# Kernel tuning notes

Hardware: AMD Instinct MI355X
Metric: run time of the kernel (lower is better)

## Reference

```python
import jax, jax.numpy as jnp
from jax import lax

D_MODEL = 1024
BATCH = 4
SEQ = 8192
DEPTH = 1
DEC_BATCH = 16
DEC_SEQ = 32
PAST_LEN = 2048

CHUNK = 64
EPS = 1e-6
ROPE_BASE = 10000.0
H_RET = 4
W_RET = D_MODEL // 2
DH_RET = W_RET // H_RET
H_ML = 4
W_ML = D_MODEL // 2
DH_ML = W_ML // H_ML
CONV_W = 4
PEER_HEADS = 8
N_KEYS = 128
N_EXPERTS = N_KEYS * N_KEYS
PEER_TOPK = 16
PEER_DQ = 256
PEER_DQ_HALF = PEER_DQ // 2
PEER_BLOCK = 256
D_PLE = 256
N_IN = 4 * W_RET + 3 * W_ML + 2 * H_ML + 2 * D_MODEL


def rmsnorm(x, g):
    xf = x.astype(jnp.float32)
    y = xf * lax.rsqrt(jnp.mean(xf * xf, axis=-1, keepdims=True) + EPS)
    return (y * g.astype(jnp.float32)).astype(x.dtype)


def head_rmsnorm(y, g):
    B, T, H, d = y.shape
    y = y * lax.rsqrt(jnp.mean(y * y, axis=-1, keepdims=True) + EPS)
    return y.reshape(B, T, H * d) * g.astype(jnp.float32)


def rope(x, pos):
    half = x.shape[-1] // 2
    inv = ROPE_BASE ** (-jnp.arange(half, dtype=jnp.float32) / half)
    ang = pos.astype(jnp.float32)[:, None] * inv[None, :]
    cos = jnp.cos(ang)[None, :, None, :]
    sin = jnp.sin(ang)[None, :, None, :]
    x1, x2 = x[..., :half], x[..., half:]
    return jnp.concatenate([x1 * cos - x2 * sin, x1 * sin + x2 * cos], axis=-1)


def split_cols(z):
    sizes = (W_RET, W_RET, W_RET, W_RET, W_ML, W_ML, W_ML, H_ML, H_ML, D_MODEL, D_MODEL)
    out = []
    off = 0
    for s in sizes:
        out.append(z[..., off:off + s])
        off += s
    return out


def causal_conv(x, buf, w, b):
    T = x.shape[1]
    xp = jnp.concatenate([buf, x], axis=1)
    y = b + xp[:, 0:T] * w[0]
    for j in range(1, CONV_W):
        y = y + xp[:, j:j + T] * w[j]
    return y, xp[:, T:]


def retention_chunkwise(q, k, v, s0):
    B, T, H, dk = q.shape
    dv = v.shape[-1]
    L = min(CHUNK, T)
    nc = T // L
    to_c = lambda t: t.reshape(B, nc, L, H, t.shape[-1]).transpose(0, 3, 1, 2, 4)
    q, k, v = to_c(q), to_c(k), to_c(v)
    lg = jnp.log1p(-jnp.exp2(-5.0 - jnp.arange(H, dtype=jnp.float32)))
    idx = jnp.arange(L, dtype=jnp.float32)
    diff = idx[:, None] - idx[None, :]
    dmask = jnp.where(diff >= 0, jnp.exp(lg[:, None, None] * jnp.maximum(diff, 0.0)), 0.0)
    scores = jnp.einsum('bhcid,bhcsd->bhcis', q, k) * dmask[None, :, None]
    o = jnp.einsum('bhcis,bhcse->bhcie', scores, v)
    w_end = jnp.exp(lg[:, None] * (L - 1 - idx)[None, :])
    ds = jnp.einsum('bhcsd,bhcse->bhcde', k * w_end[None, :, None, :, None], v)
    g_chunk = jnp.exp(lg * L)[None, :, None, None]

    def step(s, ds_c):
        return g_chunk * s + ds_c, s

    s_fin, s_prev = lax.scan(step, s0, jnp.moveaxis(ds, 2, 0))
    s_prev = jnp.moveaxis(s_prev, 0, 2)
    w_read = jnp.exp(lg[:, None] * (idx + 1.0)[None, :])
    o = o + jnp.einsum('bhcid,bhcde->bhcie', q * w_read[None, :, None, :, None], s_prev)
    return o.transpose(0, 2, 3, 1, 4).reshape(B, T, H, dv), s_fin


def mlstm_chunkwise(q, k, v, ig, fg, c0, n0, m0):
    B, T, H, dk = q.shape
    L = min(CHUNK, T)
    nc = T // L
    to_c = lambda t: t.reshape(B, nc, L, H, t.shape[-1]).transpose(1, 0, 3, 2, 4)
    to_cg = lambda t: t.reshape(B, nc, L, H).transpose(1, 0, 3, 2)
    causal = jnp.tril(jnp.ones((L, L), dtype=bool))

    def step(carry, xs):
        c, n, m = carry
        qc, kc, vc, ic, lfc = xs
        F = jnp.cumsum(lfc, axis=-1)
        log_d = jnp.where(causal, ic[..., None, :] + F[..., :, None] - F[..., None, :], -jnp.inf)
        inter = m[..., None] + F
        m_t = jnp.maximum(inter, jnp.max(log_d, axis=-1))
        dw = jnp.exp(log_d - m_t[..., None])
        a = jnp.exp(inter - m_t)
        s = jnp.einsum('bhid,bhsd->bhis', qc, kc) * dw
        num = jnp.einsum('bhis,bhse->bhie', s, vc) + a[..., None] * jnp.einsum('bhid,bhde->bhie', qc, c)
        den = jnp.sum(s, axis=-1) + a * jnp.einsum('bhid,bhd->bhi', qc, n)
        hc = num / jnp.maximum(jnp.abs(den), jnp.exp(-m_t))[..., None]
        m_new = m_t[..., -1]
        w_end = jnp.exp(ic + F[..., -1:] - F - m_new[..., None])
        a_end = jnp.exp(m + F[..., -1] - m_new)
        kw = kc * w_end[..., None]
        c_new = a_end[..., None, None] * c + jnp.einsum('bhsd,bhse->bhde', kw, vc)
        n_new = a_end[..., None] * n + jnp.sum(kw, axis=-2)
        return (c_new, n_new, m_new), hc

    logf = jax.nn.log_sigmoid(fg)
    (c, n, m), h = lax.scan(step, (c0, n0, m0), (to_c(q), to_c(k), to_c(v), to_cg(ig), to_cg(logf)))
    h = h.transpose(1, 0, 3, 2, 4).reshape(B, T, H, -1)
    return h, c, n, m


def peer_ffn(h, w_pq, peer_keys, peer_u, peer_v):
    B, T, D = h.shape
    n = B * T
    nb = -(-n // PEER_BLOCK)
    flat = jnp.pad(h.reshape(n, D), ((0, nb * PEER_BLOCK - n), (0, 0)))

    def one_block(xb):
        q = (xb @ w_pq).reshape(PEER_BLOCK, PEER_HEADS, 2, PEER_DQ_HALF)
        s = jnp.einsum('tnhd,nhkd->tnhk', q, peer_keys).astype(jnp.float32)
        s1, i1 = lax.top_k(s[:, :, 0], PEER_TOPK)
        s2, i2 = lax.top_k(s[:, :, 1], PEER_TOPK)
        cand = (s1[..., :, None] + s2[..., None, :]).reshape(PEER_BLOCK, PEER_HEADS, PEER_TOPK * PEER_TOPK)
        sc, ci = lax.top_k(cand, PEER_TOPK)
        e = (jnp.take_along_axis(i1, ci // PEER_TOPK, axis=-1) * N_KEYS
             + jnp.take_along_axis(i2, ci % PEER_TOPK, axis=-1))
        g = jax.nn.softmax(sc, axis=-1)
        act = jax.nn.gelu(jnp.einsum('td,tnkd->tnk', xb, peer_u[e]).astype(jnp.float32), approximate=False)
        return jnp.einsum('tnk,tnkd->td', (g * act).astype(xb.dtype), peer_v[e])

    out = lax.map(one_block, flat.reshape(nb, PEER_BLOCK, D))
    return out.reshape(nb * PEER_BLOCK, D)[:n].reshape(B, T, D)


def hybrid_layer(x, p, pos, s_ret, c_ml, n_ml, m_ml, conv_buf,
                 g_mix, w_in, g_ret_gn, w_mq, w_mk, conv_w, conv_b, b_i, b_f, g_ml_gn, w_skip,
                 w_up_r, w_up_m, w_out, g_ffn, w_pq, peer_keys, peer_u, peer_v, g_ple, w_pg, w_ple):
    B, T, _ = x.shape
    f32 = jnp.float32
    dt = x.dtype
    h = rmsnorm(x, g_mix)
    z = h @ w_in
    q_r, k_r, v_r, gt_r, xm, v_m, o_m, i_m, f_m, gate_r, gate_m = split_cols(z)
    heads = lambda t, H: t.astype(f32).reshape(B, T, H, -1)
    q_r = rope(heads(q_r, H_RET), pos)
    k_r = rope(heads(k_r, H_RET), pos) * (DH_RET ** -0.5)
    o_ret, s_ret_new = retention_chunkwise(q_r, k_r, heads(v_r, H_RET), s_ret.astype(f32))
    y_r = jax.nn.silu(gt_r.astype(f32)) * head_rmsnorm(o_ret, g_ret_gn)
    xc, conv_new = causal_conv(xm, conv_buf.astype(dt), conv_w, conv_b)
    c = jax.nn.silu(xc.astype(f32))
    ch = c.reshape(B, T, H_ML, DH_ML)
    q_m = jnp.einsum('bthd,hde->bthe', ch, w_mq.astype(f32))
    k_m = jnp.einsum('bthd,hde->bthe', ch, w_mk.astype(f32)) * (DH_ML ** -0.5)
    ig = i_m.astype(f32) + b_i.astype(f32)
    fg = f_m.astype(f32) + b_f.astype(f32)
    h_m, c_new, n_new, m_new = mlstm_chunkwise(q_m, k_m, heads(v_m, H_ML), ig, fg,
                                               c_ml.astype(f32), n_ml.astype(f32), m_ml.astype(f32))
    y_m = jax.nn.sigmoid(o_m.astype(f32)) * (head_rmsnorm(h_m, g_ml_gn) + w_skip.astype(f32) * c)
    merged = (jax.nn.sigmoid(gate_r) * (y_r.astype(dt) @ w_up_r)
              + jax.nn.sigmoid(gate_m) * (y_m.astype(dt) @ w_up_m))
    x = x + merged @ w_out
    x = x + peer_ffn(rmsnorm(x, g_ffn), w_pq, peer_keys, peer_u, peer_v)
    x = x + (p @ w_ple) * jax.nn.sigmoid(rmsnorm(x, g_ple) @ w_pg)
    return x, s_ret_new, c_new, n_new, m_new, conv_new


def setup_inputs(seed: int = 0) -> dict:
    key = jax.random.key(seed)
    ks = jax.random.split(key, 32)
    f32 = jnp.float32
    nrm = lambda k, shape, scale: scale * jax.random.normal(k, shape, f32)
    gain = lambda k, shape: 1.0 + 0.05 * jax.random.normal(k, shape, f32)
    return {
        "x_prompt": nrm(ks[0], (BATCH, SEQ, D_MODEL), 1.0),
        "x_sample": nrm(ks[1], (DEC_BATCH, DEC_SEQ, D_MODEL), 1.0),
        "p_prompt": nrm(ks[2], (DEPTH, BATCH, SEQ, D_PLE), 1.0),
        "p_sample": nrm(ks[3], (DEPTH, DEC_BATCH, DEC_SEQ, D_PLE), 1.0),
        "state_ret": nrm(ks[4], (DEPTH, DEC_BATCH, H_RET, DH_RET, DH_RET), 0.5),
        "state_mlstm_C": nrm(ks[5], (DEPTH, DEC_BATCH, H_ML, DH_ML, DH_ML), 0.3),
        "state_mlstm_n": nrm(ks[6], (DEPTH, DEC_BATCH, H_ML, DH_ML), 0.3),
        "state_mlstm_m": nrm(ks[7], (DEPTH, DEC_BATCH, H_ML), 1.0),
        "state_conv": nrm(ks[8], (DEPTH, DEC_BATCH, CONV_W - 1, W_ML), 1.0),
        "g_mix": gain(ks[9], (DEPTH, D_MODEL)),
        "w_in": nrm(ks[10], (DEPTH, D_MODEL, N_IN), D_MODEL ** -0.5),
        "g_ret_gn": gain(ks[11], (DEPTH, W_RET)),
        "w_mq": nrm(ks[12], (DEPTH, H_ML, DH_ML, DH_ML), DH_ML ** -0.5),
        "w_mk": nrm(ks[13], (DEPTH, H_ML, DH_ML, DH_ML), DH_ML ** -0.5),
        "conv_w": nrm(ks[14], (DEPTH, CONV_W, W_ML), CONV_W ** -0.5),
        "conv_b": nrm(ks[15], (DEPTH, W_ML), 0.02),
        "b_i": nrm(ks[16], (DEPTH, H_ML), 0.1),
        "b_f": jnp.linspace(3.0, 6.0, H_ML, dtype=f32)[None, :] + nrm(ks[17], (DEPTH, H_ML), 0.1),
        "g_ml_gn": gain(ks[18], (DEPTH, W_ML)),
        "w_skip": gain(ks[19], (DEPTH, W_ML)),
        "w_up_r": nrm(ks[20], (DEPTH, W_RET, D_MODEL), W_RET ** -0.5),
        "w_up_m": nrm(ks[21], (DEPTH, W_ML, D_MODEL), W_ML ** -0.5),
        "w_out": nrm(ks[22], (DEPTH, D_MODEL, D_MODEL), D_MODEL ** -0.5),
        "g_ffn": gain(ks[23], (DEPTH, D_MODEL)),
        "w_pq": nrm(ks[24], (DEPTH, D_MODEL, PEER_HEADS * PEER_DQ), D_MODEL ** -0.5),
        "peer_keys": nrm(ks[25], (DEPTH, PEER_HEADS, 2, N_KEYS, PEER_DQ_HALF), PEER_DQ_HALF ** -0.5),
        "peer_u": nrm(ks[26], (DEPTH, N_EXPERTS, D_MODEL), D_MODEL ** -0.5),
        "peer_v": nrm(ks[27], (DEPTH, N_EXPERTS, D_MODEL), 0.1),
        "g_ple": gain(ks[28], (DEPTH, D_MODEL)),
        "w_pg": nrm(ks[29], (DEPTH, D_MODEL, D_MODEL), D_MODEL ** -0.5),
        "w_ple": nrm(ks[30], (DEPTH, D_PLE, D_MODEL), D_PLE ** -0.5),
        "g_final": gain(ks[31], (D_MODEL,)),
    }


def reference(x_prompt, x_sample, p_prompt, p_sample, state_ret, state_mlstm_C, state_mlstm_n,
# ... rest of the reference not shown
```

## Files before the change

### kernel.hip

```cpp
#include <hip/hip_runtime.h>
#include <hip/hip_cooperative_groups.h>
#include <cstdio>
namespace cg = cooperative_groups;

typedef unsigned short bfu;
typedef __attribute__((ext_vector_type(8))) short bf16x8;
typedef __attribute__((ext_vector_type(16))) float f32x16;

#define MT 33280
#define MP 32768
#define NTHREADS 256
#define EPS 1e-6f

struct Params {
  const float *xp, *xs, *pp, *ps, *st_ret, *st_C, *st_n, *st_m, *st_conv, *g_mix, *w_in, *g_ret_gn, *w_mq,
      *w_mk, *conv_w, *conv_b, *b_i, *b_f, *g_ml_gn, *w_skip, *w_up_r, *w_up_m, *w_out, *g_ffn, *w_pq,
      *peer_keys, *peer_u, *peer_v, *g_ple, *w_pg, *w_ple, *g_final;
  float* out;
  char* ws;
};

constexpr size_t O_WT_IN = 0;
constexpr size_t O_WT_UPR = O_WT_IN + 5632ull * 1024 * 2;
constexpr size_t O_WT_UPM = O_WT_UPR + 1024ull * 512 * 2;
// ... 101 lines not shown
__device__ __forceinline__ unsigned xb_add(unsigned* p, unsigned v) { return __hip_atomic_fetch_add(p, v, __ATOMIC_RELAXED, __HIP_MEMORY_SCOPE_AGENT); }
__device__ __forceinline__ unsigned xb_xcc_id() { return (unsigned)__builtin_amdgcn_s_getreg((3 << 11) | 20) & 0xFu; }
#define XB_SPIN(cond, bar) do { unsigned _sp = 0; while (cond) { __builtin_amdgcn_s_sleep(1); \
    if ((++_sp & 255u) == 0u) { if (xb_ld(&(bar)[XB_TMO])) break; if (_sp > XB_SPIN_CAP) { atomicAdd(&(bar)[XB_TMO], 1u); break; } } } } while (0)
struct XcdBarrier { unsigned* bar; unsigned x; volatile LAS unsigned* st; };
__device__ __forceinline__ XcdBarrier xcd_barrier_post(unsigned* bar, volatile LAS unsigned* st) {
  XcdBarrier b; b.bar = bar; b.x = xb_xcc_id(); b.st = st;
  if (threadIdx.x == 0) (void)xb_add(&bar[XB_XCNT(b.x)], 1u);
  return b;
}
__device__ __forceinline__ void xcd_barrier_complete(unsigned* bar, unsigned x, unsigned& nloc, unsigned& nx) {
  const unsigned G = gridDim.x * gridDim.y * gridDim.z;
  unsigned sum, cnt, mine, sp = 0u;
  for (;;) {
    sum = 0u; cnt = 0u; mine = 0u;
#pragma unroll
    for (unsigned j = 0; j < 16; ++j) { const unsigned c = xb_ld(&bar[XB_XCNT(j)]); sum += c; cnt += (c > 0u) ? 1u : 0u; mine = (j == x) ? c : mine; }
    if (sum == G) break;
    __builtin_amdgcn_s_sleep(1);
    if ((++sp & 255u) == 0u) { if (xb_ld(&bar[XB_TMO])) break; if (sp > XB_SPIN_CAP) { atomicAdd(&bar[XB_TMO], 1u); break; } }
  }
  nloc = mine > 0u ? mine : 1u; nx = cnt > 0u ? cnt : 1u;
}
__device__ __forceinline__ void xcd_barrier(const XcdBarrier& b) {
  asm volatile("s_waitcnt vmcnt(0)" ::: "memory");
  __syncthreads();
  if (threadIdx.x == 0) {
    unsigned* bar = b.bar;
    __builtin_amdgcn_s_waitcnt(0);
    unsigned nloc = b.st[0], nx = b.st[1];
    if (nloc == 0u) { xcd_barrier_complete(bar, b.x, nloc, nx); b.st[0] = nloc; b.st[1] = nx; }
    const unsigned old = xb_add(&bar[XB_XSUB(b.x)], 1u);
    const unsigned gen = old / nloc;
    if (old + 1u == (gen + 1u) * nloc) {
      __builtin_amdgcn_fence(__ATOMIC_RELEASE, "agent");
      asm volatile("s_waitcnt vmcnt(0)" ::: "memory");
      const unsigned og = xb_add(&bar[XB_TOP], 1u);
      const unsigned tg = og / nx;
      if (og + 1u == (tg + 1u) * nx) xb_add(&bar[XB_TOPGEN], 1u);
      else XB_SPIN(xb_ld(&bar[XB_TOPGEN]) == tg, bar);
      __builtin_amdgcn_fence(__ATOMIC_ACQUIRE, "agent");
      xb_add(&bar[XB_XGEN(b.x)], 1u);
      asm volatile("s_waitcnt vmcnt(0)" ::: "memory");
    } else {
      XB_SPIN(xb_ld(&bar[XB_XGEN(b.x)]) == gen, bar);
      __builtin_amdgcn_fence(__ATOMIC_ACQUIRE, "agent");
      asm volatile("s_waitcnt vmcnt(0)" ::: "memory");
    }
  }
  __syncthreads();
}

__device__ __forceinline__ void gemm_acc(f32x16 (&acc)[2][2], const bfu* __restrict__ A, int lda,
                                         const bfu* __restrict__ Bt, int ldb, int K, bfu* sA, bfu*  ) {
  const int tid = threadIdx.x, lane = tid & 63, w = tid >> 6, wm = w & 1, wn = w >> 1;
  const int lr = tid >> 3;
  const int kc = ((tid & 7) ^ ((tid >> 4) & 7)) * 8;
  const bfu* Ap = A + (size_t)lr * lda + kc;
  const bfu* Bp = Bt + (size_t)lr * ldb + kc;
  const size_t a32 = (size_t)32 * lda, b32 = (size_t)32 * ldb;
  char* sbase = (char*)sA;
  char* ldst = sbase + tid * 16;
#define GISSUE(stage, k)                                                                                       \
  _Pragma("unroll") for (int i_ = 0; i_ < 4; ++i_) {                                                           \
    __builtin_amdgcn_global_load_lds((const unsigned*)(Ap + i_ * a32 + (k)),                                   \
                                     (LAS unsigned*)(ldst + (stage) * 32768 + i_ * 4096), 16, 0, 0);           \
    __builtin_amdgcn_global_load_lds((const unsigned*)(Bp + i_ * b32 + (k)),                                   \
                                     (LAS unsigned*)(ldst + (stage) * 32768 + 16384 + i_ * 4096), 16, 0, 0);   \
  }
  const int sw = (lane >> 1) & 7, hh = lane >> 5;
  const int rowA = (wm * 64 + (lane & 31)) * 128, rowB = (wn * 32 + (lane & 31)) * 128;
  __syncthreads();
  GISSUE(0, 0)
  int cur = 0;
  for (int k0 = 0; k0 < K; k0 += 64) {
    asm volatile("s_waitcnt vmcnt(0)" ::: "memory");
    __syncthreads();
    if (k0 + 64 < K) { GISSUE(cur ^ 1, k0 + 64) }
    const char* cA = sbase + cur * 32768;
    const char* cB = cA + 16384;
    __builtin_amdgcn_s_setprio(1);
#pragma unroll
    for (int ks = 0; ks < 4; ++ks) {
      const int pos = ((2 * ks + hh) ^ sw) * 16;
      bf16x8 af[2], bfr[2];
#pragma unroll
      for (int mi = 0; mi < 2; ++mi) af[mi] = *(const bf16x8*)(cA + rowA + mi * 32 * 128 + pos);
#pragma unroll
      for (int ni = 0; ni < 2; ++ni) bfr[ni] = *(const bf16x8*)(cB + rowB + ni * 64 * 128 + pos);
#pragma unroll
      for (int mi = 0; mi < 2; ++mi)
#pragma unroll
        for (int ni = 0; ni < 2; ++ni)
          acc[mi][ni] = __builtin_amdgcn_mfma_f32_32x32x16_bf16(af[mi], bfr[ni], acc[mi][ni], 0, 0, 0);
    }
    __builtin_amdgcn_s_setprio(0);
    cur ^= 1;
  }
}
#define gemm_acc1 gemm_acc
__device__ __forceinline__ void zero_acc(f32x16 (&acc)[2][2]) {
#pragma unroll
  for (int a = 0; a < 2; ++a)
#pragma unroll
    for (int b = 0; b < 2; ++b)
#pragma unroll
      for (int i = 0; i < 16; ++i) acc[a][b][i] = 0.f;
}
#define EPI_BEGIN                                                      \
  const int e_lane = threadIdx.x & 63, e_w = threadIdx.x >> 6;         \
  const int e_wm = e_w & 1, e_wn = e_w >> 1;                            \
  const int cl = e_wn * 32 + (e_lane & 31);                             \
  _Pragma("unroll") for (int mi = 0; mi < 2; ++mi)                      \
  _Pragma("unroll") for (int q = 0; q < 4; ++q) {                       \
    const int r0 = e_wm * 64 + mi * 32 + q * 8 + 4 * (e_lane >> 5);
#define EPI_END }

#define ST_LD 136
#define ST32_LD 132
__device__ __forceinline__ void copyout_bf16(const bfu* sT, bfu* dst, int ld) {
  const int tid = threadIdx.x;
#pragma unroll
  for (int i = 0; i < 8; ++i) {
    int id = tid + i * 256, row = id >> 4, c8 = (id & 15) * 8;
    *(uint4*)(dst + (size_t)row * ld + c8) = *(const uint4*)(sT + row * ST_LD + c8);
  }
}
__device__ __forceinline__ void stage_rm(bfu* sT, const f32x16 (&acc)[2][2], float sc) {
  EPI_BEGIN
#pragma unroll
    for (int j = 0; j < 4; ++j) {
      sT[(r0 + j) * ST_LD + cl] = f2bf(acc[mi][0][q * 4 + j] * sc);
      sT[(r0 + j) * ST_LD + cl + 64] = f2bf(acc[mi][1][q * 4 + j] * sc);
    }
  EPI_END
}

__device__ __forceinline__ void tile_map(int L, int nM, int nN, int& pm, int& pn) {
  const int nwg = nM * nN;
  const int q = nwg >> 3, r = nwg & 7, xcd = L & 7, off = L >> 3;
  int wgid = (xcd < r ? xcd * (q + 1) : r * (q + 1) + (xcd - r) * q) + off;
  const int nig = 8 * nN, gid = wgid / nig, fm = gid * 8;
  const int gsz = (nM - fm) < 8 ? (nM - fm) : 8;
  pm = fm + (wgid % nig) % gsz;
  pn = (wgid % nig) / gsz;
}
__device__ void transpose_w(const float* __restrict__ src, int K, int N, int src_ld, bfu* __restrict__ dst,
                            int remap, int gtid, int gstride) {
  int total = N * (K / 8);
  for (int i = gtid; i < total; i += gstride) {
    int n = i % N, kg = i / N;
    int col = (remap && n >= 3584) ? n + 8 : n;
    float v[8];
#pragma unroll
    for (int j = 0; j < 8; ++j) v[j] = src[(size_t)(kg * 8 + j) * src_ld + col];
    uint4 o;
    o.x = pack2(v[0], v[1]); o.y = pack2(v[2], v[3]); o.z = pack2(v[4], v[5]); o.w = pack2(v[6], v[7]);
    *(uint4*)(dst + (size_t)n * K + kg * 8) = o;
  }
}
__device__ void transpose_w_lds(const float* __restrict__ src, int K, int N, int src_ld, bfu* __restrict__ dst,
                                int remap, float* st, int boff) {
  const int tid = threadIdx.x;
  const int tilesN = N >> 6, ntile = (K >> 6) * tilesN;
  for (int t = (int)((blockIdx.x + gridDim.x - (boff % gridDim.x)) % gridDim.x); t < ntile; t += gridDim.x) {
    const int kt = t / tilesN, nt = t - kt * tilesN;
    {
      const int row = tid >> 2, c16 = (tid & 3) * 16;
      const int n0 = nt * 64 + c16;
      const int col = (remap && n0 >= 3584) ? n0 + 8 : n0;
      const float* sp = src + (size_t)(kt * 64 + row) * src_ld + col;
#pragma unroll
      for (int j = 0; j < 4; ++j) {
        float4 v = *(const float4*)(sp + j * 4);
        float* d = st + row * 65 + c16 + j * 4;
        d[0] = v.x; d[1] = v.y; d[2] = v.z; d[3] = v.w;
      }
    }
    __syncthreads();
    {
      const int n = tid >> 2, kc = (tid & 3) * 16;
#pragma unroll
      for (int hf = 0; hf < 2; ++hf) {
        float f[8];
#pragma unroll
        for (int j = 0; j < 8; ++j) f[j] = st[(kc + hf * 8 + j) * 65 + n];
        uint4 o;
        o.x = pack2(f[0], f[1]); o.y = pack2(f[2], f[3]); o.z = pack2(f[4], f[5]); o.w = pack2(f[6], f[7]);
        *(uint4*)(dst + (size_t)(nt * 64 + n) * K + kt * 64 + kc + hf * 8) = o;
      }
    }
    __syncthreads();
  }
}
__device__ void convert_bf(const float* __restrict__ src, bfu* __restrict__ dst, size_t n8, int gtid, int gstride) {
  for (size_t i = gtid; i < n8; i += gstride) {
    float4 a = *(const float4*)(src + i * 8), b = *(const float4*)(src + i * 8 + 4);
    uint4 o;
    o.x = pack2(a.x, a.y); o.y = pack2(a.z, a.w); o.z = pack2(b.x, b.y); o.w = pack2(b.z, b.w);
    *(uint4*)(dst + i * 8) = o;
  }
}

__device__ void prep_rows(const Params& P) {
  const int lane = threadIdx.x & 63, w = threadIdx.x >> 6;
  bfu* hbuf = (bfu*)(P.ws + SLOT(0));
  float* gpre = (float*)(P.ws + O_GPRE);
  for (int r = blockIdx.x * 4 + w; r < MT; r += gridDim.x * 4) {
    const float* xr = xrow(P, r);
    float4 v[4];
    float ss = 0.f;
#pragma unroll
    for (int i = 0; i < 4; ++i) {
      v[i] = *(const float4*)(xr + i * 256 + lane * 4);
      ss += v[i].x * v[i].x + v[i].y * v[i].y + v[i].z * v[i].z + v[i].w * v[i].w;
    }
    ss = wave_sum(ss);
    float rstd = rsqrtf(ss * (1.f / 1024.f) + EPS);
    float ga[8];
#pragma unroll
    for (int j = 0; j < 8; ++j) ga[j] = 0.f;
#pragma unroll
    for (int i = 0; i < 4; ++i) {
      float4 g = *(const float4*)(P.g_mix + i * 256 + lane * 4);
      float hv[4] = {v[i].x * rstd * g.x, v[i].y * rstd * g.y, v[i].z * rstd * g.z, v[i].w * rstd * g.w};
      uint2 o; o.x = pack2(hv[0], hv[1]); o.y = pack2(hv[2], hv[3]);
      *(uint2*)(hbuf + (size_t)r * 1024 + i * 256 + lane * 4) = o;
#pragma unroll
      for (int j = 0; j < 4; ++j) {
        const float* wr = P.w_in + (size_t)(i * 256 + lane * 4 + j) * 5640 + 3584;
        float4 w0 = *(const float4*)wr, w1 = *(const float4*)(wr + 4);
        ga[0] += hv[j] * w0.x; ga[1] += hv[j] * w0.y; ga[2] += hv[j] * w0.z; ga[3] += hv[j] * w0.w;
        ga[4] += hv[j] * w1.x; ga[5] += hv[j] * w1.y; ga[6] += hv[j] * w1.z; ga[7] += hv[j] * w1.w;
      }
    }
    float si = reduce4(ga[0], ga[1], ga[2], ga[3]);
    float sf = reduce4(ga[4], ga[5], ga[6], ga[7]);
    if ((lane & 15) == 0) {
      int k = lane >> 4;
      gpre[(size_t)r * 8 + k] = si + P.b_i[k];
      gpre[(size_t)r * 8 + 4 + k] = sf + P.b_f[k];
    }
  }
}
__device__ void gate_scan(const Params& P) {
  const int lane = threadIdx.x & 63, w = threadIdx.x >> 6;
  const float* gpre = (const float*)(P.ws + O_GPRE);
  for (int item = blockIdx.x * 4 + w; item < 528 * 4; item += gridDim.x * 4) {
    int tile = item >> 2, h = item & 3;
    int row0, L;
    if (tile < 512) { row0 = tile * 64; L = 64; } else { row0 = MP + (tile - 512) * 32; L = 32; }
    const int s = lane;
    bool valid = s < L;
    float ig = valid ? gpre[(size_t)(row0 + s) * 8 + h] : -INFINITY;
    float fg = valid ? gpre[(size_t)(row0 + s) * 8 + 4 + h] : 0.f;
    float lf = valid ? (fminf(fg, 0.f) - log1pf(__expf(-fabsf(fg)))) : 0.f;
    float F = lf;
#pragma unroll
    for (int o = 1; o < 64; o <<= 1) { float t = __shfl_up(F, o); if (lane >= o) F += t; }
    float u = valid ? ig - F : -INFINITY;
    float cm = u;
#pragma unroll
    for (int o = 1; o < 64; o <<= 1) { float t = __shfl_up(cm, o); if (lane >= o) cm = fmaxf(cm, t); }
    if (valid) {
      size_t gi = (size_t)(row0 + s) * 4 + h;
      ((float*)(P.ws + O_FQ))[gi] = F;
      ((float*)(P.ws + O_UQ))[gi] = u;
      ((float*)(P.ws + O_CMQ))[gi] = cm;
      if (s == L - 1) {
        ((float*)(P.ws + O_FL))[tile * 4 + h] = F;
        ((float*)(P.ws + O_UC))[tile * 4 + h] = cm;
      }
    }
  }
}

__device__ void phase_prep(const Params& P, char* smem) {
  const int gtid = blockIdx.x * NTHREADS + threadIdx.x, gstride = gridDim.x * NTHREADS;
  prep_rows(P);
  transpose_w_lds(P.w_in, 1024, 5632, 5640, (bfu*)(P.ws + O_WT_IN), 1, (float*)smem, 0);
  transpose_w_lds(P.w_up_r, 512, 1024, 1024, (bfu*)(P.ws + O_WT_UPR), 0, (float*)smem, 1408);
  transpose_w_lds(P.w_up_m, 512, 1024, 1024, (bfu*)(P.ws + O_WT_UPM), 0, (float*)smem, 1536);
  transpose_w_lds(P.w_out, 1024, 1024, 1024, (bfu*)(P.ws + O_WT_OUT), 0, (float*)smem, 1664);
  transpose_w_lds(P.w_pq, 1024, 2048, 2048, (bfu*)(P.ws + O_WT_PQ), 0, (float*)smem, 1920);
  transpose_w_lds(P.w_pg, 1024, 1024, 1024, (bfu*)(P.ws + O_WT_PG), 0, (float*)smem, 2432);
  transpose_w_lds(P.w_ple, 256, 1024, 1024, (bfu*)(P.ws + O_WT_PLE), 0, (float*)smem, 2688);
  for (int h = 0; h < 4; ++h) {
    transpose_w_lds(P.w_mq + h * 16384, 128, 128, 128, (bfu*)(P.ws + O_WT_MQ) + h * 16384, 0, (float*)smem, 2752 + h * 8);
    transpose_w_lds(P.w_mk + h * 16384, 128, 128, 128, (bfu*)(P.ws + O_WT_MK) + h * 16384, 0, (float*)smem, 2756 + h * 8);
  }
  convert_bf(P.peer_keys, (bfu*)(P.ws + O_KEYS), 16 * 128 * 128 / 8, gtid, gstride);
  float* ct = (float*)(P.ws + O_COS); float* st = (float*)(P.ws + O_SIN);
  for (int i = gtid; i < 8192 * 64; i += gstride) {
    int pos = i >> 6, j = i & 63;
    float inv = exp2f(-(float)j * (13.287712379549449f / 64.f));
    float angf = (float)pos * inv;
    double a = (double)angf;
    double k = rint(a * 0.15915494309189535);
    float r = (float)(a - k * 6.283185307179586);
    ct[i] = __cosf(r); st[i] = __sinf(r);
  }
}

__device__ void phase_gemm1(const Params& P, char* smem) {
  bfu* sA = (bfu*)smem; bfu* sB = sA + 128 * 72;
  const bfu* hbuf = (const bfu*)(P.ws + SLOT(0));
  const bfu* wt = (const bfu*)(P.ws + O_WT_IN);
  const float* ct = (const float*)(P.ws + O_COS); const float* stb = (const float*)(P.ws + O_SIN);
  for (int t = blockIdx.x; t < 260 * 44; t += gridDim.x) {
    int mt, nt; tile_map(t, 260, 44, mt, nt);
    f32x16 acc[2][2]; zero_acc(acc);
    gemm_acc(acc, hbuf + (size_t)mt * 128 * 1024, 1024, wt + (size_t)nt * 128 * 1024, 1024, 1024, sA, sB);
    const int rbase = mt * 128;
    const bool prompt = rbase < MP;
    int region = nt >> 2, hh = nt & 3;
    bfu* sT = (bfu*)smem;
    __syncthreads();
    if (region <= 1) {
      float sc = region == 1 ? 0.08838834764831845f : 1.f;
      EPI_BEGIN
#pragma unroll
        for (int j = 0; j < 4; ++j) {
          int rr = rbase + r0 + j;
          int pos = prompt ? (rr & 8191) : 2048 + ((rr - MP) & 31);
          float c = ct[pos * 64 + cl], sn = stb[pos * 64 + cl];
          float a = acc[mi][0][q * 4 + j], b = acc[mi][1][q * 4 + j];
          sT[(r0 + j) * ST_LD + cl] = f2bf((a * c - b * sn) * sc);
          sT[(r0 + j) * ST_LD + cl + 64] = f2bf((a * sn + b * c) * sc);
        }
      EPI_END
      __syncthreads();
      copyout_bf16(sT, (bfu*)(P.ws + SLOT(2 + region)) + (size_t)rbase * 512 + hh * 128, 512);
    } else if (region == 2 || region == 5) {
      EPI_BEGIN
        uint2 va, vb;
        va.x = pack2(acc[mi][0][q * 4 + 0], acc[mi][0][q * 4 + 1]); va.y = pack2(acc[mi][0][q * 4 + 2], acc[mi][0][q * 4 + 3]);
        vb.x = pack2(acc[mi][1][q * 4 + 0], acc[mi][1][q * 4 + 1]); vb.y = pack2(acc[mi][1][q * 4 + 2], acc[mi][1][q * 4 + 3]);
        *(uint2*)(sT + cl * ST_LD + r0) = va;
        *(uint2*)(sT + (cl + 64) * ST_LD + r0) = vb;
      EPI_END
      __syncthreads();
      bfu* dst = (bfu*)(P.ws + SLOT(region == 2 ? 4 : 7));
#pragma unroll
      for (int i = 0; i < 8; ++i) {
        int id = threadIdx.x + i * 256, e = id >> 4, c8 = (id & 15) * 8;
        size_t o;
        if (prompt) { int bb = rbase >> 13, tt = (rbase & 8191) + c8; o = ((size_t)((bb * 4 + hh) * 128 + e)) * 8192 + tt; }
        else { int rs = rbase - MP + c8, bb = rs >> 5, tt = rs & 31; o = SB_T + ((size_t)((bb * 4 + hh) * 128 + e)) * 32 + tt; }
        *(uint4*)(dst + o) = *(const uint4*)(sT + e * ST_LD + c8);
      }
    } else if (region == 3 || region == 4 || region == 6) {
      stage_rm(sT, acc, 1.f);
      __syncthreads();
      copyout_bf16(sT, (bfu*)(P.ws + SLOT(region == 3 ? 5 : (region == 4 ? 6 : 8))) + (size_t)rbase * 512 + hh * 128, 512);
    } else {
      int gi = nt - 28;
      stage_rm(sT, acc, 1.f);
      __syncthreads();
      copyout_bf16(sT, (bfu*)(P.ws + SLOT(gi < 8 ? 9 : 11)) + (size_t)rbase * 1024 + (gi & 7) * 128, 1024);
    }
  }
}

__device__ void phase_conv(const Params& P) {
  const int gtid = blockIdx.x * NTHREADS + threadIdx.x, gstride = gridDim.x * NTHREADS;
  const bfu* xm = (const bfu*)(P.ws + SLOT(6));
  bfu* cb = (bfu*)(P.ws + SLOT(0));
  for (int i = gtid; i < MT * 64; i += gstride) {
    int r = i >> 6, c0 = (i & 63) * 8;
    int t, T, bb; bool prompt = r < MP;
    if (prompt) { bb = r >> 13; t = r & 8191; T = 8192; } else { int rs = r - MP; bb = rs >> 5; t = rs & 31; T = 32; }
    float y[8];
#pragma unroll
    for (int j = 0; j < 8; ++j) y[j] = P.conv_b[c0 + j];
#pragma unroll
    for (int k = 0; k < 4; ++k) {
      int tt = t - 3 + k;
      float xv[8];
      if (tt >= 0) {
        uint4 v = *(const uint4*)(xm + (size_t)(r - 3 + k) * 512 + c0);
        xv[0] = bf2f(v.x & 0xffff); xv[1] = bf2f(v.x >> 16); xv[2] = bf2f(v.y & 0xffff); xv[3] = bf2f(v.y >> 16);
        xv[4] = bf2f(v.z & 0xffff); xv[5] = bf2f(v.z >> 16); xv[6] = bf2f(v.w & 0xffff); xv[7] = bf2f(v.w >> 16);
      } else if (!prompt) {
        const float* sp = P.st_conv + (size_t)(bb * 3 + (tt + 3)) * 512 + c0;
#pragma unroll
        for (int j = 0; j < 8; ++j) xv[j] = sp[j];
      } else {
#pragma unroll
        for (int j = 0; j < 8; ++j) xv[j] = 0.f;
      }
#pragma unroll
      for (int j = 0; j < 8; ++j) y[j] += xv[j] * P.conv_w[k * 512 + c0 + j];
    }
    if (t >= T - 3) {
      uint4 v = *(const uint4*)(xm + (size_t)r * 512 + c0);
      float* dst = (prompt ? P.out + OO_CONVP : P.out + OO_CONVS) + (size_t)(bb * 3 + (t - (T - 3))) * 512 + c0;
      dst[0] = bf2f(v.x & 0xffff); dst[1] = bf2f(v.x >> 16); dst[2] = bf2f(v.y & 0xffff); dst[3] = bf2f(v.y >> 16);
      dst[4] = bf2f(v.z & 0xffff); dst[5] = bf2f(v.z >> 16); dst[6] = bf2f(v.w & 0xffff); dst[7] = bf2f(v.w >> 16);
    }
    uint4 o;
#pragma unroll
    for (int j = 0; j < 8; ++j) y[j] = y[j] * sigmoidf_(y[j]);
    o.x = pack2(y[0], y[1]); o.y = pack2(y[2], y[3]); o.z = pack2(y[4], y[5]); o.w = pack2(y[6], y[7]);
    *(uint4*)(cb + (size_t)r * 512 + c0) = o;
  }
}

__device__ void m_fold(const Params& P) {
  const int gtid = blockIdx.x * NTHREADS + threadIdx.x;
  const float* FL = (const float*)(P.ws + O_FL); const float* UC = (const float*)(P.ws + O_UC);
  float* MCS = (float*)(P.ws + O_MCS);
  if (gtid < 16) {
    int b = gtid >> 2, h = gtid & 3;
    float m = 0.f;
    for (int c = 0; c < 128; c += 8) {
      float fl[8], uc[8];
#pragma unroll
      for (int k = 0; k < 8; ++k) { fl[k] = FL[(b * 128 + c + k) * 4 + h]; uc[k] = UC[(b * 128 + c + k) * 4 + h]; }
#pragma unroll
      for (int k = 0; k < 8; ++k) { MCS[gtid * 128 + c + k] = m; m = fl[k] + fmaxf(m, uc[k]); }
    }
  } else if (gtid < 16 + 64) {
    int bh = gtid - 16;
    MCS[2048 + bh] = P.st_m[bh];
  }
}
__device__ void phase_mqk(const Params& P, char* smem) {
  bfu* sA = (bfu*)smem; bfu* sB = sA + 128 * 72;
  const bfu* cb = (const bfu*)(P.ws + SLOT(0));
  for (int t = blockIdx.x; t < 260 * 8; t += gridDim.x) {
    int mt = t >> 3, which = (t >> 2) & 1, hh = t & 3;
    const bfu* wt = (const bfu*)(P.ws + (which ? O_WT_MK : O_WT_MQ)) + hh * 16384;
    f32x16 acc[2][2]; zero_acc(acc);
    gemm_acc(acc, cb + (size_t)mt * 128 * 512 + hh * 128, 512, wt, 128, 128, sA, sB);
    bfu* dst = (bfu*)(P.ws + SLOT(which ? 13 : 1));
    float sc = which ? 0.08838834764831845f : 1.f;
    bfu* sT = (bfu*)smem;
    __syncthreads();
    stage_rm(sT, acc, sc);
    __syncthreads();
    copyout_bf16(sT, dst + (size_t)mt * 128 * 512 + hh * 128, 512);
  }
}

struct Item { int b, h, c, row0, L, T, chunk, bh; bool prompt; size_t vt_off; };
__device__ __forceinline__ Item decode_item(int idx) {
  Item it;
  if (idx < 2048) {
    it.prompt = true; it.b = idx >> 9; it.h = (idx >> 7) & 3; it.c = idx & 127; it.row0 = it.b * 8192 + it.c * 64;
    it.L = 64; it.T = 8192; it.chunk = it.b * 128 + it.c; it.bh = it.b * 4 + it.h;
    it.vt_off = ((size_t)(it.bh * 128)) * 8192 + it.c * 64;
  } else {
    int si = idx - 2048; it.prompt = false; it.b = si >> 2; it.h = si & 3; it.c = 0; it.row0 = MP + it.b * 32;
    it.L = 32; it.T = 32; it.chunk = 512 + it.b; it.bh = it.b * 4 + it.h;
    it.vt_off = SB_T + ((size_t)(it.bh * 128)) * 32;
  }
  return it;
}
__device__ __forceinline__ bfu* ds_ptr(const Params& P, int mixer, int idx) {
  if (idx < 2048) return (bfu*)P.out + ((size_t)(mixer * 2048 + idx)) * 16384;
  return (bfu*)(P.ws + O_DSS) + ((size_t)(mixer * 64 + (idx - 2048))) * 16384;
}
__device__ __forceinline__ float ret_lg(int h) { return log1pf(-exp2f(-5.f - (float)h)); }

__device__ void phaseA_item(const Params& P, int mixer, int idx, char* smem) {
  const int tid = threadIdx.x, lane = tid & 63, w = tid >> 6, wm = w & 1, wn = w >> 1;
  Item it = decode_item(idx);
  bfu* sK = (bfu*)smem; bfu* sV = sK + 128 * 72;
  float* sw = (float*)(sV + 128 * 72);
  float* sm = sw + 64;
  const int L = it.L, h = it.h;
  const bfu* Ksrc = (const bfu*)(P.ws + SLOT(mixer == 0 ? 3 : 13)) + (size_t)it.row0 * 512 + h * 128;
  const bfu* Vsrc = (const bfu*)(P.ws + SLOT(mixer == 0 ? 4 : 7)) + it.vt_off;
  uint4 kreg[4], vreg[4];
#pragma unroll
  for (int i = 0; i < 4; ++i) {
    int id = tid + i * 256, s = id & 63, dc = (id >> 6) * 8;
    kreg[i] = make_uint4(0, 0, 0, 0);
    if (s < L) kreg[i] = *(const uint4*)(Ksrc + (size_t)s * 512 + dc);
    int e = id >> 3, sc = (id & 7) * 8;
    vreg[i] = make_uint4(0, 0, 0, 0);
    if (sc < L) vreg[i] = *(const uint4*)(Vsrc + (size_t)e * it.T + sc);
  }
  if (mixer == 0) {
    if (tid < 64) { float lg = ret_lg(h); sw[tid] = tid < L ? __expf(lg * (float)(L - 1 - tid)) : 0.f; }
  } else {
    const float* FL = (const float*)(P.ws + O_FL); const float* UC = (const float*)(P.ws + O_UC);
    float mc = ((const float*)(P.ws + O_MCS))[idx];
    float Ml = fmaxf(mc, UC[it.chunk * 4 + h]);
    if (tid < 64) sw[tid] = tid < L ? __expf(((const float*)(P.ws + O_UQ))[(size_t)(it.row0 + tid) * 4 + h] - Ml) : 0.f;
    if (tid == 0) {
      ((float*)(P.ws + O_AEND))[idx] = __expf(mc - Ml);
      if (!it.prompt) P.out[OO_MS + it.bh] = FL[it.chunk * 4 + h] + Ml;
      else if (it.c == 127) P.out[OO_MP + it.bh] = FL[it.chunk * 4 + h] + Ml;
    }
  }
  __syncthreads();
#pragma unroll
  for (int i = 0; i < 4; ++i) {
    int id = tid + i * 256, s = id & 63, dc = (id >> 6) * 8;
    uint4 v = kreg[i];
    float ww = sw[s];
    unsigned vv[4] = {v.x, v.y, v.z, v.w};
#pragma unroll
    for (int j = 0; j < 4; ++j) {
      sK[(dc + 2 * j) * 72 + s] = f2bf(bf2f(vv[j] & 0xffff) * ww);
      sK[(dc + 2 * j + 1) * 72 + s] = f2bf(bf2f(vv[j] >> 16) * ww);
    }
  }
#pragma unroll
  for (int i = 0; i < 4; ++i) {
    int id = tid + i * 256, e = id >> 3, sc = (id & 7) * 8;
    *(uint4*)(sV + e * 72 + sc) = vreg[i];
  }
  __syncthreads();
  f32x16 acc[2][2]; zero_acc(acc);
#pragma unroll
  for (int ks = 0; ks < 4; ++ks) {
    bf16x8 af[2], bfr[2];
#pragma unroll
    for (int mi = 0; mi < 2; ++mi)
      af[mi] = *(const bf16x8*)(sK + (wm * 64 + mi * 32 + (lane & 31)) * 72 + ks * 16 + (lane >> 5) * 8);
#pragma unroll
    for (int ni = 0; ni < 2; ++ni)
      bfr[ni] = *(const bf16x8*)(sV + (wn * 32 + ni * 64 + (lane & 31)) * 72 + ks * 16 + (lane >> 5) * 8);
#pragma unroll
    for (int mi = 0; mi < 2; ++mi)
#pragma unroll
      for (int ni = 0; ni < 2; ++ni)
        acc[mi][ni] = __builtin_amdgcn_mfma_f32_32x32x16_bf16(af[mi], bfr[ni], acc[mi][ni], 0, 0, 0);
  }
  bfu* dS = ds_ptr(P, mixer, idx);
  EPI_BEGIN
#pragma unroll
    for (int ni = 0; ni < 2; ++ni) {
      int e = cl + ni * 64;
      uint2 o; o.x = pack2(acc[mi][ni][q * 4 + 0], acc[mi][ni][q * 4 + 1]); o.y = pack2(acc[mi][ni][q * 4 + 2], acc[mi][ni][q * 4 + 3]);
      *(uint2*)(dS + e * 128 + r0) = o;
    }
  EPI_END
  if (mixer == 1 && tid < 128) {
    float s = 0.f;
#pragma unroll
    for (int j = 0; j < 8; ++j) { float f[8]; unpack8(*(const uint4*)(sK + tid * 72 + j * 8), f);
#pragma unroll
      for (int k = 0; k < 8; ++k) s += f[k]; }
    ((float*)(P.ws + O_DN))[(size_t)idx * 128 + tid] = s;
  }
  __syncthreads();
}

__device__ void phase_scan(const Params& P) {
  const int gtid = blockIdx.x * NTHREADS + threadIdx.x, gstride = gridDim.x * NTHREADS;
  const float* AE = (const float*)(P.ws + O_AEND);
  for (int i = gtid; i < 131072; i += gstride) {
    int mixer = i >> 16, bh = (i >> 12) & 15, eo = (i & 4095) * 4;
    int h = bh & 3;
    float gch = __expf(ret_lg(h) * 64.f);
    float st[4];
#pragma unroll
    for (int j = 0; j < 4; ++j) st[j] = 0.f;
    bfu* base = (bfu*)P.out + ((size_t)(mixer * 2048 + bh * 128)) * 16384 + eo;
    for (int c = 0; c < 128; c += 8) {
      uint2 v[8];
#pragma unroll
      for (int k = 0; k < 8; ++k) v[k] = *(const uint2*)(base + (size_t)(c + k) * 16384);
#pragma unroll
      for (int k = 0; k < 8; ++k) {
        float dec = mixer == 0 ? gch : AE[bh * 128 + c + k];
        float d0 = bf2f(v[k].x & 0xffff), d1 = bf2f(v[k].x >> 16), d2 = bf2f(v[k].y & 0xffff), d3 = bf2f(v[k].y >> 16);
        uint2 o; o.x = pack2(st[0], st[1]); o.y = pack2(st[2], st[3]);
        *(uint2*)(base + (size_t)(c + k) * 16384) = o;
        st[0] = dec * st[0] + d0; st[1] = dec * st[1] + d1; st[2] = dec * st[2] + d2; st[3] = dec * st[3] + d3;
      }
    }
    float* o = P.out + (mixer == 0 ? OO_RETP : OO_CP) + (size_t)bh * 16384;
    int e = eo >> 7, d0i = eo & 127;
#pragma unroll
    for (int j = 0; j < 4; ++j) o[(d0i + j) * 128 + e] = st[j];
  }
  for (int i = gtid; i < 2 * 64 * 2048; i += gstride) {
    int mixer = i >> 17, bh = (i >> 11) & 63, eo = (i & 2047) * 8;
    int h = bh & 3;
    int e = eo >> 7, d0 = eo & 127;
    const float* s0 = (mixer == 0 ? P.st_ret : P.st_C) + (size_t)bh * 16384;
    float st[8];
#pragma unroll
    for (int j = 0; j < 8; ++j) st[j] = s0[(d0 + j) * 128 + e];
    bfu* p = (bfu*)(P.ws + O_DSS) + ((size_t)(mixer * 64 + bh)) * 16384 + eo;
    float d[8]; unpack8(*(const uint4*)p, d);
    *(uint4*)p = pack8(st);
    float dec = mixer == 0 ? __expf(ret_lg(h) * 32.f) : AE[2048 + bh];
    float* o = P.out + (mixer == 0 ? OO_RETS : OO_CS) + (size_t)bh * 16384;
#pragma unroll
    for (int j = 0; j < 8; ++j) o[(d0 + j) * 128 + e] = dec * st[j] + d[j];
  }
  float* DN = (float*)(P.ws + O_DN);
  for (int i = gtid; i < 16 * 128; i += gstride) {
    int bh = i >> 7, d = i & 127;
    float n = 0.f;
    for (int c = 0; c < 128; ++c) {
      size_t o = (size_t)(bh * 128 + c) * 128 + d;
      float v = DN[o]; DN[o] = n; n = AE[bh * 128 + c] * n + v;
    }
    P.out[OO_NP + i] = n;
  }
  for (int i = gtid; i < 64 * 128; i += gstride) {
    int bh = i >> 7, d = i & 127;
    size_t o = (size_t)(2048 + bh) * 128 + d;
    float n0 = P.st_n[i]; float v = DN[o]; DN[o] = n0;
    P.out[OO_NS + i] = AE[2048 + bh] * n0 + v;
  }
}

__device__ void phaseC_item(const Params& P, int mixer, int idx, char* smem) {
  const int tid = threadIdx.x, lane = tid & 63, w = tid >> 6;
  Item it = decode_item(idx);
  const int L = it.L, h = it.h;
  bfu* sQ = (bfu*)smem;
  bfu* sKV = sQ + 64 * 136;
  bfu* sP = sKV + 128 * 72;
  bfu* sS = sP + 64 * 72;
  float* sO = (float*)sS;
  float* sRow = (float*)(sS + 128 * 136);
  const bfu* Qsrc = (const bfu*)(P.ws + SLOT(mixer == 0 ? 2 : 1)) + (size_t)it.row0 * 512 + h * 128;
  const bfu* Ksrc = (const bfu*)(P.ws + SLOT(mixer == 0 ? 3 : 13)) + (size_t)it.row0 * 512 + h * 128;
  const bfu* Vsrc = (const bfu*)(P.ws + SLOT(mixer == 0 ? 4 : 7)) + it.vt_off;
  const bfu* Ssrc = ds_ptr(P, mixer, idx);
  const float lg = ret_lg(h);
  uint4 vpre[4];
#pragma unroll
  for (int i = 0; i < 4; ++i) {
    int id = tid + i * 256, e = id >> 3, sc = (id & 7) * 8;
    vpre[i] = make_uint4(0, 0, 0, 0);
    if (sc < L) vpre[i] = *(const uint4*)(Vsrc + (size_t)e * it.T + sc);
  }
#pragma unroll
  for (int i = 0; i < 4; ++i) {
    int id = tid + i * 256, s = id >> 4, dc = (id & 15) * 8;
    uint4 vq = make_uint4(0, 0, 0, 0), vk = vq;
    if (s < L) { vq = *(const uint4*)(Qsrc + (size_t)s * 512 + dc); vk = *(const uint4*)(Ksrc + (size_t)s * 512 + dc); }
    *(uint4*)(sQ + s * 136 + dc) = vq;
    *(uint4*)(sKV + s * 136 + dc) = vk;
  }
#pragma unroll
  for (int i = 0; i < 8; ++i) {
    int id = tid + i * 256, e = id >> 4, dc = (id & 15) * 8;
    *(uint4*)(sS + e * 136 + dc) = *(const uint4*)(Ssrc + e * 128 + dc);
  }
  if (tid < 64) {
    int i = tid;
    if (mixer == 0) {
      sRow[128 + i] = __expf(lg * (float)(i + 1));
    } else {
      float mc = ((const float*)(P.ws + O_MCS))[idx];
      size_t gi = (size_t)(it.row0 + i) * 4 + h;
      bool valid = i < L;
      float u = valid ? ((const float*)(P.ws + O_UQ))[gi] : -INFINITY;
      float M = valid ? fmaxf(mc, ((const float*)(P.ws + O_CMQ))[gi]) : 0.f;
      float F = valid ? ((const float*)(P.ws + O_FQ))[gi] : 0.f;
      sRow[i] = u; sRow[64 + i] = M; sRow[128 + i] = valid ? __expf(mc - M) : 0.f;
      sRow[256 + i] = __expf(-(F + M));
    }
// ... 669 lines not shown
```

Before: 3.177 ms.

## Use 256x128 tiles with triple-buffered direct-to-LDS loads for input projection GEMM

Replaces the 128x128 input-projection GEMM tile with a 256-row by 128-column tile. Operands are loaded straight into LDS through global_load_lds, with a three-stage pipeline, swizzled LDS layout and s_setprio around the MFMA block. The epilogue is factored out and run twice, once per 128-row half. The larger tile doubles reuse of each weight tile and halves the number of tiles, which cuts global traffic and loop overhead. In exchange it needs more LDS and accumulator registers, which may lower occupancy, and the reinterpret_cast of acc halves assumes a particular layout.

Result: no change. 3.156 ms (-0.7%).

```diff
diff --git a/kernel.hip b/kernel.hip
--- a/kernel.hip
+++ b/kernel.hip
@@ -427,63 +427,129 @@
   }
 }
 
+__device__ __forceinline__ void gemm_acc256(f32x16 (&acc)[4][2], const bfu* __restrict__ A, int lda,
+                                            const bfu* __restrict__ Bt, int ldb, int K, char* sbase) {
+  const int tid = threadIdx.x, lane = tid & 63, w = tid >> 6, wm = w & 1, wn = w >> 1;
+  const int kc = ((tid & 3) ^ ((tid >> 4) & 3)) * 8;
+  const bfu* Ap = A + (size_t)(tid >> 2) * lda + kc;
+  const bfu* Bp = Bt + (size_t)(tid >> 2) * ldb + kc;
+  const size_t a64 = (size_t)64 * lda, b64 = (size_t)64 * ldb;
+  char* ldst = sbase + tid * 16;
+#define GISSUE256(stage, k)                                                                                      \
+  {                                                                                                              \
+    char* d_ = ldst + (stage) * 24576;                                                                           \
+    __builtin_amdgcn_global_load_lds((const unsigned*)(Ap + (k)), (LAS unsigned*)(d_), 16, 0, 0);                \
+    __builtin_amdgcn_global_load_lds((const unsigned*)(Ap + a64 + (k)), (LAS unsigned*)(d_ + 4096), 16, 0, 0);   \
+    __builtin_amdgcn_global_load_lds((const unsigned*)(Ap + 2 * a64 + (k)), (LAS unsigned*)(d_ + 8192), 16, 0, 0);  \
+    __builtin_amdgcn_global_load_lds((const unsigned*)(Ap + 3 * a64 + (k)), (LAS unsigned*)(d_ + 12288), 16, 0, 0); \
+    __builtin_amdgcn_global_load_lds((const unsigned*)(Bp + (k)), (LAS unsigned*)(d_ + 16384), 16, 0, 0);        \
+    __builtin_amdgcn_global_load_lds((const unsigned*)(Bp + b64 + (k)), (LAS unsigned*)(d_ + 20480), 16, 0, 0);  \
+  }
+  const int sw = (lane >> 2) & 3, hh = lane >> 5;
+  const int rowA = (wm * 64 + (lane & 31)) * 64, rowB = (wn * 32 + (lane & 31)) * 64;
+  const int nk = K >> 5;
+  __syncthreads();
+  asm volatile("s_waitcnt vmcnt(0)" ::: "memory");
+  GISSUE256(0, 0)
+  if (nk > 1) GISSUE256(1, 32)
+  int st = 0;
+  for (int kt = 0; kt < nk; ++kt) {
+    if (kt + 1 < nk) asm volatile("s_waitcnt vmcnt(6)" ::: "memory");
+    else asm volatile("s_waitcnt vmcnt(0)" ::: "memory");
+    asm volatile("s_waitcnt lgkmcnt(0)" ::: "memory");
+    __builtin_amdgcn_s_barrier();
+    asm volatile("" ::: "memory");
+    if (kt + 2 < nk) { const int s2 = st >= 1 ? st - 1 : 2; GISSUE256(s2, (kt + 2) * 32) }
+    const char* cA = sbase + st * 24576;
+    const char* cB = cA + 16384;
+    __builtin_amdgcn_s_setprio(1);
+#pragma unroll
+    for (int ks = 0; ks < 2; ++ks) {
+      const int pos = ((2 * ks + hh) ^ sw) * 16;
+      bf16x8 af[4], bfr[2];
+#pragma unroll
+      for (int mi = 0; mi < 4; ++mi) af[mi] = *(const bf16x8*)(cA + rowA + ((mi >> 1) * 128 + (mi & 1) * 32) * 64 + pos);
+#pragma unroll
+      for (int ni = 0; ni < 2; ++ni) bfr[ni] = *(const bf16x8*)(cB + rowB + ni * 64 * 64 + pos);
+#pragma unroll
+      for (int mi = 0; mi < 4; ++mi)
+#pragma unroll
+        for (int ni = 0; ni < 2; ++ni)
+          acc[mi][ni] = __builtin_amdgcn_mfma_f32_32x32x16_bf16(af[mi], bfr[ni], acc[mi][ni], 0, 0, 0);
+    }
+    __builtin_amdgcn_s_setprio(0);
+    st = st == 2 ? 0 : st + 1;
+  }
+}
+
+__device__ __forceinline__ void gemm1_epilogue(const Params& P, char* smem, f32x16 (&acc)[2][2], const int rbase, const int nt,
+                                               const float* ct, const float* stb) {
+    const bool prompt = rbase < MP;
+  int region = nt >> 2, hh = nt & 3;
+  bfu* sT = (bfu*)smem;
+  __syncthreads();
+  if (region <= 1) {
+    float sc = region == 1 ? 0.08838834764831845f : 1.f;
+    EPI_BEGIN
+#pragma unroll
+      for (int j = 0; j < 4; ++j) {
+        int rr = rbase + r0 + j;
+        int pos = prompt ? (rr & 8191) : 2048 + ((rr - MP) & 31);
+        float c = ct[pos * 64 + cl], sn = stb[pos * 64 + cl];
+        float a = acc[mi][0][q * 4 + j], b = acc[mi][1][q * 4 + j];
+        sT[(r0 + j) * ST_LD + cl] = f2bf((a * c - b * sn) * sc);
+        sT[(r0 + j) * ST_LD + cl + 64] = f2bf((a * sn + b * c) * sc);
+      }
+    EPI_END
+    __syncthreads();
+    copyout_bf16(sT, (bfu*)(P.ws + SLOT(2 + region)) + (size_t)rbase * 512 + hh * 128, 512);
+  } else if (region == 2 || region == 5) {
+    EPI_BEGIN
+      uint2 va, vb;
+      va.x = pack2(acc[mi][0][q * 4 + 0], acc[mi][0][q * 4 + 1]); va.y = pack2(acc[mi][0][q * 4 + 2], acc[mi][0][q * 4 + 3]);
+      vb.x = pack2(acc[mi][1][q * 4 + 0], acc[mi][1][q * 4 + 1]); vb.y = pack2(acc[mi][1][q * 4 + 2], acc[mi][1][q * 4 + 3]);
+      *(uint2*)(sT + cl * ST_LD + r0) = va;
+      *(uint2*)(sT + (cl + 64) * ST_LD + r0) = vb;
+    EPI_END
+    __syncthreads();
+    bfu* dst = (bfu*)(P.ws + SLOT(region == 2 ? 4 : 7));
+#pragma unroll
+    for (int i = 0; i < 8; ++i) {
+      int id = threadIdx.x + i * 256, e = id >> 4, c8 = (id & 15) * 8;
+      size_t o;
+      if (prompt) { int bb = rbase >> 13, tt = (rbase & 8191) + c8; o = ((size_t)((bb * 4 + hh) * 128 + e)) * 8192 + tt; }
+      else { int rs = rbase - MP + c8, bb = rs >> 5, tt = rs & 31; o = SB_T + ((size_t)((bb * 4 + hh) * 128 + e)) * 32 + tt; }
+      *(uint4*)(dst + o) = *(const uint4*)(sT + e * ST_LD + c8);
+    }
+  } else if (region == 3 || region == 4 || region == 6) {
+    stage_rm(sT, acc, 1.f);
+    __syncthreads();
+    copyout_bf16(sT, (bfu*)(P.ws + SLOT(region == 3 ? 5 : (region == 4 ? 6 : 8))) + (size_t)rbase * 512 + hh * 128, 512);
+  } else {
+    int gi = nt - 28;
+    stage_rm(sT, acc, 1.f);
+    __syncthreads();
+    copyout_bf16(sT, (bfu*)(P.ws + SLOT(gi < 8 ? 9 : 11)) + (size_t)rbase * 1024 + (gi & 7) * 128, 1024);
+  }
+
+}
+
 __device__ void phase_gemm1(const Params& P, char* smem) {
-  bfu* sA = (bfu*)smem; bfu* sB = sA + 128 * 72;
   const bfu* hbuf = (const bfu*)(P.ws + SLOT(0));
   const bfu* wt = (const bfu*)(P.ws + O_WT_IN);
   const float* ct = (const float*)(P.ws + O_COS); const float* stb = (const float*)(P.ws + O_SIN);
-  for (int t = blockIdx.x; t < 260 * 44; t += gridDim.x) {
-    int mt, nt; tile_map(t, 260, 44, mt, nt);
-    f32x16 acc[2][2]; zero_acc(acc);
-    gemm_acc(acc, hbuf + (size_t)mt * 128 * 1024, 1024, wt + (size_t)nt * 128 * 1024, 1024, 1024, sA, sB);
-    const int rbase = mt * 128;
-    const bool prompt = rbase < MP;
-    int region = nt >> 2, hh = nt & 3;
-    bfu* sT = (bfu*)smem;
-    __syncthreads();
-    if (region <= 1) {
-      float sc = region == 1 ? 0.08838834764831845f : 1.f;
-      EPI_BEGIN
-#pragma unroll
-        for (int j = 0; j < 4; ++j) {
-          int rr = rbase + r0 + j;
-          int pos = prompt ? (rr & 8191) : 2048 + ((rr - MP) & 31);
-          float c = ct[pos * 64 + cl], sn = stb[pos * 64 + cl];
-          float a = acc[mi][0][q * 4 + j], b = acc[mi][1][q * 4 + j];
-          sT[(r0 + j) * ST_LD + cl] = f2bf((a * c - b * sn) * sc);
-          sT[(r0 + j) * ST_LD + cl + 64] = f2bf((a * sn + b * c) * sc);
-        }
-      EPI_END
-      __syncthreads();
-      copyout_bf16(sT, (bfu*)(P.ws + SLOT(2 + region)) + (size_t)rbase * 512 + hh * 128, 512);
-    } else if (region == 2 || region == 5) {
-      EPI_BEGIN
-        uint2 va, vb;
-        va.x = pack2(acc[mi][0][q * 4 + 0], acc[mi][0][q * 4 + 1]); va.y = pack2(acc[mi][0][q * 4 + 2], acc[mi][0][q * 4 + 3]);
-        vb.x = pack2(acc[mi][1][q * 4 + 0], acc[mi][1][q * 4 + 1]); vb.y = pack2(acc[mi][1][q * 4 + 2], acc[mi][1][q * 4 + 3]);
-        *(uint2*)(sT + cl * ST_LD + r0) = va;
-        *(uint2*)(sT + (cl + 64) * ST_LD + r0) = vb;
-      EPI_END
-      __syncthreads();
-      bfu* dst = (bfu*)(P.ws + SLOT(region == 2 ? 4 : 7));
-#pragma unroll
-      for (int i = 0; i < 8; ++i) {
-        int id = threadIdx.x + i * 256, e = id >> 4, c8 = (id & 15) * 8;
-        size_t o;
-        if (prompt) { int bb = rbase >> 13, tt = (rbase & 8191) + c8; o = ((size_t)((bb * 4 + hh) * 128 + e)) * 8192 + tt; }
-        else { int rs = rbase - MP + c8, bb = rs >> 5, tt = rs & 31; o = SB_T + ((size_t)((bb * 4 + hh) * 128 + e)) * 32 + tt; }
-        *(uint4*)(dst + o) = *(const uint4*)(sT + e * ST_LD + c8);
-      }
-    } else if (region == 3 || region == 4 || region == 6) {
-      stage_rm(sT, acc, 1.f);
-      __syncthreads();
-      copyout_bf16(sT, (bfu*)(P.ws + SLOT(region == 3 ? 5 : (region == 4 ? 6 : 8))) + (size_t)rbase * 512 + hh * 128, 512);
-    } else {
-      int gi = nt - 28;
-      stage_rm(sT, acc, 1.f);
-      __syncthreads();
-      copyout_bf16(sT, (bfu*)(P.ws + SLOT(gi < 8 ? 9 : 11)) + (size_t)rbase * 1024 + (gi & 7) * 128, 1024);
-    }
+  for (int t = blockIdx.x; t < 130 * 44; t += gridDim.x) {
+    int mt, nt; tile_map(t, 130, 44, mt, nt);
+    f32x16 acc[4][2];
+#pragma unroll
+    for (int a = 0; a < 4; ++a)
+#pragma unroll
+      for (int b = 0; b < 2; ++b)
+#pragma unroll
+        for (int i = 0; i < 16; ++i) acc[a][b][i] = 0.f;
+    gemm_acc256(acc, hbuf + (size_t)mt * 256 * 1024, 1024, wt + (size_t)nt * 128 * 1024, 1024, 1024, smem);
+    gemm1_epilogue(P, smem, reinterpret_cast<f32x16(&)[2][2]>(acc[0]), mt * 256, nt, ct, stb);
+    gemm1_epilogue(P, smem, reinterpret_cast<f32x16(&)[2][2]>(acc[2]), mt * 256 + 128, nt, ct, stb);
   }
 }
 
```
